# Optimization experiments

Hardware: AMD Instinct MI355X
Metric: run time of the kernel (lower is better)

The kernel has to match this reference:

```python
"""Hybrid bidirectional encoder trunk: 2 layers applied with shared weights to two request groups.

Layer 0 (even): pre-RMSNorm -> one combined input projection whose columns are split into
  mixer A (2-D neighbourhood attention, 8 heads x 64, learned per-head 2-D relative bias),
  mixer B (GQA 8 q heads / 2 kv heads x 64, per-head RMS-normalised q/k, 2-D axial rotary,
  dense bidirectional, swept in 128-query blocks) and a SiLU gate of width 1024; the two head
  groups are concatenated, multiplied by silu(gate), projected out, added to the residual.
Layer 1 (odd): pre-RMSNorm -> one combined input projection giving the MLA query latent, the
  compressed KV latent, the decoupled rotary key and a SiLU gate of width 1024; multi-head latent
  attention (16 heads, nope 64 + rope 32, v 64), gated, projected out, residual add.
Final RMSNorm.

Inputs : x_prompt (BATCH, SEQ, D_MODEL), x_sample (DEC_BATCH, DEC_SEQ, D_MODEL), weights.
Outputs: (y_prompt (BATCH, SEQ, D_MODEL), y_sample (DEC_BATCH, DEC_SEQ, D_MODEL)).
Token t sits at grid row t // GRID_W, column t % GRID_W; ROWS = seq_len // GRID_W.
"""
import jax, jax.numpy as jnp
from jax import lax

D_MODEL = 1024
BATCH = 8
SEQ = 4096
DEPTH = 2
DEC_BATCH = 2
DEC_SEQ = 16384

GRID_W = 64
HEAD_DIM = 64
A_HEADS = 8
NA_KH = 8
NA_KW = 16
B_HEADS = 8
B_KV_HEADS = 2
B_GROUP = B_HEADS // B_KV_HEADS
C_HEADS = 16
C_NOPE = 64
C_ROPE = 32
C_V = 64
C_Q_RANK = 384
C_KV_RANK = 256
ROPE_THETA = 10000.0
Q_BLOCK = 128
EPS = 1e-6
N_EVEN = (DEPTH + 1) // 2
N_ODD = DEPTH // 2

A_WIDTH = A_HEADS * HEAD_DIM
B_WIDTH = B_HEADS * HEAD_DIM
B_KV_WIDTH = B_KV_HEADS * HEAD_DIM
MIX0_WIDTH = A_WIDTH + B_WIDTH
IN0_WIDTH = 3 * A_WIDTH + B_WIDTH + 2 * B_KV_WIDTH + MIX0_WIDTH
C_QK_DIM = C_NOPE + C_ROPE
C_WIDTH = C_HEADS * C_V
IN1_WIDTH = C_Q_RANK + C_KV_RANK + C_ROPE + C_WIDTH


def rms_norm(x, g):
    xf = x.astype(jnp.float32)
    y = xf * lax.rsqrt(jnp.mean(xf * xf, axis=-1, keepdims=True) + EPS)
    return (y * g.astype(jnp.float32)).astype(x.dtype)


def axial_angles(n_tok, rot_dim):
    """cos/sin of shape (n_tok, rot_dim // 2): first half of the rotation pairs use the
    grid row, second half the grid column."""
    n_freq = rot_dim // 4
    inv = ROPE_THETA ** (-jnp.arange(n_freq, dtype=jnp.float32) / n_freq)
    t = jnp.arange(n_tok, dtype=jnp.int32)
    row = (t // GRID_W).astype(jnp.float32)
    col = (t % GRID_W).astype(jnp.float32)
    ang = jnp.concatenate([row[:, None] * inv[None], col[:, None] * inv[None]], axis=-1)
    return jnp.cos(ang), jnp.sin(ang)


def apply_rope(x, cos, sin):
    """x: (..., S, rot_dim); rotates pairs (i, i + rot_dim/2)."""
    h = x.shape[-1] // 2
    x1 = x[..., :h].astype(jnp.float32)
    x2 = x[..., h:].astype(jnp.float32)
    return jnp.concatenate([x1 * cos - x2 * sin, x1 * sin + x2 * cos], axis=-1).astype(x.dtype)


def heads(t, n_heads, d):
    b, s, _ = t.shape
    return t.reshape(b, s, n_heads, d).transpose(0, 2, 1, 3)


def merge_heads(t):
    b, h, s, d = t.shape
    return t.transpose(0, 2, 1, 3).reshape(b, s, h * d)


def neighbourhood_attention(q, k, v, rpb):
    """2-D neighbourhood attention. q,k,v: (b, h, S, d); rpb: (h, 2*NA_KH-1, 2*NA_KW-1).
    Each query attends to a min(NA_KH, ROWS) x NA_KW window clamped inside the grid.
    Keys/values are gathered per query grid row."""
    b, h, s, d = q.shape
    rows = s // GRID_W
    kh = min(NA_KH, rows)
    kw = NA_KW
    qg = q.reshape(b, h, rows, GRID_W, d)
    kg = k.reshape(b, h, rows, GRID_W, d)
    vg = v.reshape(b, h, rows, GRID_W, d)
    col = jnp.arange(GRID_W, dtype=jnp.int32)
    col_start = jnp.clip(col - kw // 2, 0, GRID_W - kw)
    col_idx = col_start[:, None] + jnp.arange(kw, dtype=jnp.int32)[None]
    col_off = col_idx - col[:, None]
    row_start = jnp.clip(jnp.arange(rows, dtype=jnp.int32) - kh // 2, 0, rows - kh)
    scale = d ** -0.5

    def one_row(args):
        r, rs = args
        qr = lax.dynamic_index_in_dim(qg, r, axis=2, keepdims=False)
        kb = lax.dynamic_slice_in_dim(kg, rs, kh, axis=2)
        vb = lax.dynamic_slice_in_dim(vg, rs, kh, axis=2)
        kwin = kb[:, :, :, col_idx]
        vwin = vb[:, :, :, col_idx]
        row_off = rs + jnp.arange(kh, dtype=jnp.int32) - r
        bias = rpb[:, row_off[:, None, None] + NA_KH - 1,
                   col_off[None] + NA_KW - 1]
        sc = jnp.einsum('bhwd,bhrwkd->bhwrk', qr, kwin).astype(jnp.float32) * scale
        sc = sc + bias.transpose(0, 2, 1, 3)[None].astype(jnp.float32)
        p = jax.nn.softmax(sc.reshape(b, h, GRID_W, kh * kw), axis=-1)
        p = p.reshape(b, h, GRID_W, kh, kw).astype(v.dtype)
        return jnp.einsum('bhwrk,bhrwkd->bhwd', p, vwin)

    out = lax.map(one_row, (jnp.arange(rows, dtype=jnp.int32), row_start))
    return out.transpose(1, 2, 0, 3, 4).reshape(b, h, s, d)


def block_attention(q, k, v, scale):
    """Dense bidirectional attention swept over 128-query blocks.
    q: (b, hk, g, S, dk); k: (b, hk, S, dk); v: (b, hk, S, dv) -> (b, hk, g, S, dv)."""
    b, hk, g, s, dk = q.shape
    dv = v.shape[-1]
    nb = s // Q_BLOCK
    qb = q.reshape(b, hk, g, nb, Q_BLOCK, dk).transpose(3, 0, 1, 2, 4, 5)

    def one_block(qi):
        sc = jnp.einsum('bkgqd,bksd->bkgqs', qi, k).astype(jnp.float32) * scale
        p = jax.nn.softmax(sc, axis=-1).astype(v.dtype)
        return jnp.einsum('bkgqs,bksd->bkgqd', p, v)

    out = lax.map(one_block, qb)
    return out.transpose(1, 2, 3, 0, 4, 5).reshape(b, hk, g, s, dv)


def layer_even(x, g_norm, w_in, rpb, qn_g, kn_g, w_out):
    """Parallel head groups: neighbourhood attention (A) + axial-rotary GQA (B), SiLU gated."""
    b, s, _ = x.shape
    h = rms_norm(x, g_norm)
    proj = h @ w_in
    o1 = A_WIDTH
    o2 = 2 * A_WIDTH
    o3 = 3 * A_WIDTH
    o4 = o3 + B_WIDTH
    o5 = o4 + B_KV_WIDTH
    o6 = o5 + B_KV_WIDTH
    qa, ka, va, qb, kb, vb, gate = jnp.split(proj, [o1, o2, o3, o4, o5, o6], axis=-1)
    out_a = neighbourhood_attention(heads(qa, A_HEADS, HEAD_DIM), heads(ka, A_HEADS, HEAD_DIM),
                                    heads(va, A_HEADS, HEAD_DIM), rpb)
    cos, sin = axial_angles(s, HEAD_DIM)
    qh = apply_rope(rms_norm(heads(qb, B_HEADS, HEAD_DIM), qn_g), cos, sin)
    kh = apply_rope(rms_norm(heads(kb, B_KV_HEADS, HEAD_DIM), kn_g), cos, sin)
    vh = heads(vb, B_KV_HEADS, HEAD_DIM)
    qh = qh.reshape(b, B_KV_HEADS, B_GROUP, s, HEAD_DIM)
    out_b = block_attention(qh, kh, vh, HEAD_DIM ** -0.5).reshape(b, B_HEADS, s, HEAD_DIM)
    mixed = jnp.concatenate([merge_heads(out_a), merge_heads(out_b)], axis=-1)
    return x + (mixed * jax.nn.silu(gate)) @ w_out


def layer_odd(x, g_norm, w_in, qlat_g, kvlat_g, w_uq, w_ukv, w_out):
    """Multi-head latent attention with decoupled axial-rotary key, SiLU gated."""
    b, s, _ = x.shape
    h = rms_norm(x, g_norm)
    proj = h @ w_in
    cq, ckv, k_rope, gate = jnp.split(
        proj, [C_Q_RANK, C_Q_RANK + C_KV_RANK, C_Q_RANK + C_KV_RANK + C_ROPE], axis=-1)
    q = heads(rms_norm(cq, qlat_g) @ w_uq, C_HEADS, C_QK_DIM)
    kv = heads(rms_norm(ckv, kvlat_g) @ w_ukv, C_HEADS, C_NOPE + C_V)
    q_nope, q_rope = q[..., :C_NOPE], q[..., C_NOPE:]
    k_nope, v = kv[..., :C_NOPE], kv[..., C_NOPE:]
    cos, sin = axial_angles(s, C_ROPE)
    q_rope = apply_rope(q_rope, cos, sin)
    k_r = apply_rope(k_rope[:, None], cos, sin)
    k = jnp.concatenate([k_nope, jnp.broadcast_to(k_r, (b, C_HEADS, s, C_ROPE))], axis=-1)
    qf = jnp.concatenate([q_nope, q_rope], axis=-1)[:, :, None]
    out = block_attention(qf, k, v, C_QK_DIM ** -0.5)[:, :, 0]
    mixed = merge_heads(out)
    return x + (mixed * jax.nn.silu(gate)) @ w_out


def trunk(x, norm_e, w_in_e, rpb_a, qnorm_b, knorm_b, w_out_e,
          norm_o, w_in_o, qlat_g, kvlat_g, w_uq, w_ukv, w_out_o, norm_f):
    for layer in range(DEPTH):
        i = layer // 2
        if layer % 2 == 0:
            x = layer_even(x, norm_e[i], w_in_e[i], rpb_a[i], qnorm_b[i], knorm_b[i], w_out_e[i])
        else:
            x = layer_odd(x, norm_o[i], w_in_o[i], qlat_g[i], kvlat_g[i], w_uq[i], w_ukv[i],
                          w_out_o[i])
    return rms_norm(x, norm_f)


def setup_inputs(seed: int = 0) -> dict:
    key = jax.random.key(seed)
    ks = jax.random.split(key, 18)

    def nrm(k, shape, fan_in):
        return jax.random.normal(k, shape, jnp.float32) * (fan_in ** -0.5)

    def gain(k, shape):
        return 1.0 + 0.01 * jax.random.normal(k, shape, jnp.float32)

    return {
        "x_prompt": jax.random.normal(ks[0], (BATCH, SEQ, D_MODEL), jnp.float32),
        "x_sample": jax.random.normal(ks[1], (DEC_BATCH, DEC_SEQ, D_MODEL), jnp.float32),
        "norm_e": gain(ks[2], (N_EVEN, D_MODEL)),
        "w_in_e": nrm(ks[3], (N_EVEN, D_MODEL, IN0_WIDTH), D_MODEL),
        "rpb_a": 0.1 * jax.random.normal(ks[4], (N_EVEN, A_HEADS, 2 * NA_KH - 1, 2 * NA_KW - 1),
                                         jnp.float32),
        "qnorm_b": gain(ks[5], (N_EVEN, HEAD_DIM)),
        "knorm_b": gain(ks[6], (N_EVEN, HEAD_DIM)),
        "w_out_e": nrm(ks[7], (N_EVEN, MIX0_WIDTH, D_MODEL), MIX0_WIDTH),
        "norm_o": gain(ks[8], (N_ODD, D_MODEL)),
        "w_in_o": nrm(ks[9], (N_ODD, D_MODEL, IN1_WIDTH), D_MODEL),
        "qlat_g": gain(ks[10], (N_ODD, C_Q_RANK)),
        "kvlat_g": gain(ks[11], (N_ODD, C_KV_RANK)),
        "w_uq": nrm(ks[12], (N_ODD, C_Q_RANK, C_HEADS * C_QK_DIM), C_Q_RANK),
        "w_ukv": nrm(ks[13], (N_ODD, C_KV_RANK, C_HEADS * (C_NOPE + C_V)), C_KV_RANK),
        "w_out_o": nrm(ks[14], (N_ODD, C_WIDTH, D_MODEL), C_WIDTH),
        "norm_f": gain(ks[15], (D_MODEL,)),
    }


def reference(x_prompt, x_sample, norm_e, w_in_e, rpb_a, qnorm_b, knorm_b, w_out_e,
              norm_o, w_in_o, qlat_g, kvlat_g, w_uq, w_ukv, w_out_o, norm_f):
    y_prompt = trunk(x_prompt, norm_e, w_in_e, rpb_a, qnorm_b, knorm_b, w_out_e,
                     norm_o, w_in_o, qlat_g, kvlat_g, w_uq, w_ukv, w_out_o, norm_f)
    y_sample = trunk(x_sample, norm_e, w_in_e, rpb_a, qnorm_b, knorm_b, w_out_e,
                     norm_o, w_in_o, qlat_g, kvlat_g, w_uq, w_ukv, w_out_o, norm_f)
    return (y_prompt, y_sample)
```

## Files before the change

### kernel.hip

```cpp
#include <hip/hip_runtime.h>
#include <hip/hip_cooperative_groups.h>
#include <cstdio>
namespace cg = cooperative_groups;

typedef unsigned short bf16_t;
using bf16x8 = __attribute__((ext_vector_type(8))) short;
using f32x16 = __attribute__((ext_vector_type(16))) float;
typedef __bf16 bf2_t __attribute__((ext_vector_type(2)));
typedef float f2_t __attribute__((ext_vector_type(2)));
typedef unsigned u32x4 __attribute__((ext_vector_type(4)));
#define DI __device__ __forceinline__
#define MFMA(a, b, c) __builtin_amdgcn_mfma_f32_32x32x16_bf16((a), (b), (c), 0, 0, 0)

#ifndef PHASE_MASK
#define PHASE_MASK 0xFFFF
#endif
#define PH(n) if ((PHASE_MASK >> (n)) & 1)
static constexpr size_t MiB = 1ull << 20;
static constexpr float LOG2E = 1.4426950408889634f;
static constexpr float LOG2_THETA = 13.287712379549449f;

DI unsigned pk2(float a, float b) { f2_t v = {a, b}; bf2_t o = __builtin_convertvector(v, bf2_t); return __builtin_bit_cast(unsigned, o); }
DI float bflo(unsigned u) { return __uint_as_float(u << 16); }
DI float bfhi(unsigned u) { return __uint_as_float(u & 0xffff0000u); }
// ... 262 lines not shown
        const float osc = isq ? 0.125f * LOG2E : 1.f;
#pragma unroll
        for (int m = 0; m < 2; ++m) {
          f32x4 o1, o2;
#pragma unroll
          for (int j = 0; j < 4; ++j) {
            const int d1 = m * 16 + fq * 4 + j;
            const float x1 = a[m][n][j] * rs * gsrc[d1], x2 = a[m + 2][n][j] * rs * gsrc[d1 + 32];
            const float inv = fexp2(-(float)(d1 & 15) * (LOG2_THETA / 16.f));
            const float ang = (m == 0 ? frow : fcol) * inv;
            const float c = __cosf(ang), sn = __sinf(ang);
            o1[j] = (x1 * c - x2 * sn) * osc; o2[j] = (x1 * sn + x2 * c) * osc;
          }
          stg_rm4(stg, tl, m * 16 + fq * 4, o1, 1.f); stg_rm4(stg, tl, 32 + m * 16 + fq * 4, o2, 1.f);
        }
      } else {
#pragma unroll
        for (int m = 0; m < 4; ++m) {
          f32x4 o;
#pragma unroll
          for (int j = 0; j < 4; ++j) o[j] = silu(a[m][n][j]);
          stg_rm4(stg, tl, m * 16 + fq * 4, o, 1.f);
        }
      }
    }
    stg_sync();
    if (cb < 512) copy_out<8>(stg, (bf16_t*)(ws + WS_QA) + (size_t)nb * 512 + cb, 512, lane);
    else if (cb < 1024) copy_out<8>(stg, (bf16_t*)(ws + WS_KA) + (size_t)nb * 512 + (cb - 512), 512, lane);
    else if (cb < 1536) copy_out_t(stg, (bf16_t*)(ws + WS_VAT) + (size_t)tb * 512 + (size_t)(cb - 1024) * S + s0, S, lane);
    else if (cb < 2048) copy_out<8>(stg, (bf16_t*)(ws + WS_QB) + (size_t)nb * 512 + (cb - 1536), 512, lane);
    else if (cb < 2176) copy_out<8>(stg, (bf16_t*)(ws + WS_KB) + (size_t)nb * 128 + (cb - 2048), 128, lane);
    else if (cb < 2304) copy_out_t(stg, (bf16_t*)(ws + WS_VBT) + (size_t)tb * 128 + (size_t)(cb - 2176) * S + s0, S, lane);
    else copy_out<8>(stg, (bf16_t*)(ws + WS_G0) + (size_t)nb * 1024 + (cb - 2304), 1024, lane);
    stg_sync();
  }
};

struct Epi1 {
  char* ws;
  DI void operator()(f32x4 (&a)[4][2], int cb, int nb, int fr, int fq, char* stgc) const {
    bf16_t* stg = (bf16_t*)stgc;
    const int lane = fr + 16 * fq;
    if (cb >= 672 && cb < 768) return;
#pragma unroll
    for (int n = 0; n < 2; ++n) {
      const int tl = n * 16 + fr;
#pragma unroll
      for (int m = 0; m < 4; ++m) {
        if (cb < 768) stg_rm4(stg, tl, m * 16 + fq * 4, a[m][n], 1.f);
        else {
          f32x4 o;
#pragma unroll
          for (int j = 0; j < 4; ++j) o[j] = silu(a[m][n][j]);
          stg_rm4(stg, tl, m * 16 + fq * 4, o, 1.f);
        }
      }
    }
    stg_sync();
    if (cb == 640) copy_out<4>(stg, (bf16_t*)(ws + WS_LAT) + (size_t)nb * 672 + 640, 672, lane);
    else if (cb < 640) copy_out<8>(stg, (bf16_t*)(ws + WS_LAT) + (size_t)nb * 672 + cb, 672, lane);
    else copy_out<8>(stg, (bf16_t*)(ws + WS_G1) + (size_t)nb * 1024 + (cb - 768), 1024, lane);
    stg_sync();
  }
};

struct EpiUQ {
  char* ws; int gb;
  DI void operator()(f32x4 (&a)[4][2], int cb, int nb, int fr, int fq, char* stgc) const {
    bf16_t* stg = (bf16_t*)stgc;
    const int lane = fr + 16 * fq;
    const float osc = 0.10206207261596577f * LOG2E;
    int tb, S; seq_of(nb, tb, S);
#pragma unroll
    for (int n = 0; n < 2; ++n) {
      const int tl = n * 16 + fr;
      const int s = nb - tb + tl;
      const float frow = (float)(s >> 6), fcol = (float)(s & 63);
#pragma unroll
      for (int mp = 0; mp < 2; ++mp) {
        const int c32 = cb + 32 * mp;
        if ((c32 % 96) == 64) {
          f32x4 o1, o2;
#pragma unroll
          for (int j = 0; j < 4; ++j) {
            const int p = fq * 4 + j;
            const float inv = fexp2(-(float)(p & 7) * (LOG2_THETA / 8.f));
            const float ang = (p < 8 ? frow : fcol) * inv;
            const float c = __cosf(ang), sn = __sinf(ang);
            const float x1 = a[2 * mp][n][j], x2 = a[2 * mp + 1][n][j];
            o1[j] = x1 * c - x2 * sn; o2[j] = x1 * sn + x2 * c;
          }
          stg_rm4(stg, tl, 32 * mp + fq * 4, o1, osc); stg_rm4(stg, tl, 32 * mp + 16 + fq * 4, o2, osc);
        } else {
          stg_rm4(stg, tl, 32 * mp + fq * 4, a[2 * mp][n], osc); stg_rm4(stg, tl, 32 * mp + 16 + fq * 4, a[2 * mp + 1][n], osc);
        }
      }
    }
    stg_sync();
    copy_out<8>(stg, (bf16_t*)(ws + WS_QC) + (size_t)(nb - gb) * 1536 + cb, 1536, lane);
    stg_sync();
  }
};

struct EpiUKV {
  char* ws; int gb;
  DI void operator()(f32x4 (&a)[4][2], int cb, int nb, int fr, int fq, char* stgc) const {
    bf16_t* stg = (bf16_t*)stgc;
    const int lane = fr + 16 * fq;
    const int head = cb >> 7;
    int tb, S; seq_of(nb, tb, S);
    const bool isv = (cb & 64) != 0;
#pragma unroll
    for (int n = 0; n < 2; ++n) {
      const int tl = n * 16 + fr;
#pragma unroll
      for (int m = 0; m < 4; ++m) {
        if (!isv) stg_rm4(stg, tl, m * 16 + fq * 4, a[m][n], 1.f);
        else stg_tr4(stg, tl, m * 16 + fq * 4, a[m][n]);
      }
    }
    stg_sync();
    if (!isv) copy_out<8>(stg, (bf16_t*)(ws + WS_KN) + (size_t)(nb - gb) * 1024 + head * 64, 1024, lane);
    else copy_out_t(stg, (bf16_t*)(ws + WS_VT) + (size_t)(tb - gb) * 1024 + (size_t)head * 64 * S + (nb - tb), S, lane);
    stg_sync();
  }
};

struct EpiOut {
  const float* xp; const float* xs; float* out; int layer;
  DI void operator()(f32x4 (&a)[4][2], int cb, int nb, int fr, int fq, char* stgc) const {
    float* stg = (float*)stgc;
    const int lane = fr + 16 * fq;
#pragma unroll
    for (int n = 0; n < 2; ++n) {
      const int tl = n * 16 + fr;
#pragma unroll
      for (int m = 0; m < 4; ++m) *(f32x4*)(stg + tl * 68 + m * 16 + fq * 4) = a[m][n];
    }
    stg_sync();
    const float* res = layer == 0 ? (nb < 32768 ? xp + (size_t)nb * 1024 : xs + (size_t)(nb - 32768) * 1024) : out + (size_t)nb * 1024;
    float* dst = out + (size_t)nb * 1024;
#pragma unroll
    for (int j = 0; j < 8; ++j) {
      const int row = (lane >> 4) + 4 * j, c4 = (lane & 15) * 4;
      float4 v = *(const float4*)(stg + row * 68 + c4);
      const float4 rv = *(const float4*)(res + (size_t)row * 1024 + cb + c4);
      v.x += rv.x; v.y += rv.y; v.z += rv.z; v.w += rv.w;
      *(float4*)(dst + (size_t)row * 1024 + cb + c4) = v;
    }
    stg_sync();
  }
};

template <int MODE>
DI void attn_item(const bf16_t* __restrict__ Q, int ldq, const bf16_t* __restrict__ Kp, int ldk, const bf16_t* __restrict__ Kr,
                  const bf16_t* __restrict__ VT, int S, int tile0, int ntiles, bf16_t* __restrict__ G,
                  const float* __restrict__ rpb_h, int R0, int rows, char* smem) {
  constexpr int DQK = MODE == 2 ? 96 : 64;
  constexpr int NKS = DQK / 16;
  constexpr int KLD = DQK + 8;
  constexpr int NKC = MODE == 2 ? 2 : 1;
  constexpr int STAGE = 64 * 104 * 2 + 64 * 72 * 2;
  int tid = threadIdx.x;
  asm volatile("" : "+v"(tid));
  const int lane = tid & 63, w = tid >> 6, r = lane & 31, h = lane >> 5;
  const int pi_r = (r & 0x13) | ((r & 8) >> 1) | ((r & 4) << 1);

  bf16x8 qf[NKS];
  {
    const bf16_t* qp = Q + (size_t)(32 * w + r) * ldq + 8 * h;
#pragma unroll
    for (int ks = 0; ks < NKS; ++ks) qf[ks] = *(const bf16x8*)(qp + 16 * ks);
  }
  int rw = 0, rs = 0, qc = 0, cs = 0;
  if (MODE == 0) {
    rw = R0 + (w >> 1);
    rs = min(max(rw - 4, 0), rows - 8);
    qc = 32 * (w & 1) + r;
    cs = min(max(qc - 8, 0), 48);
  }
  f32x16 O0, O1;
#pragma unroll
  for (int i = 0; i < 16; ++i) { O0[i] = 0.f; O1[i] = 0.f; }
  float l = 0.f, m = 0.f;
  bool first = true, mzero = true;

  const bf16_t* kp[NKC]; const bf16_t* vp[1];
  int krow[NKC], kcol[NKC]; long kstep[NKC];
#pragma unroll
  for (int i = 0; i < NKC; ++i) {
    const int c = i == 0 ? tid : 512 + (tid & 255);
    if (MODE == 2) {
      const int row = c / 12, kc = c - 12 * row;
      krow[i] = row; kcol[i] = kc * 8;
      kp[i] = kc < 8 ? Kp + (size_t)(tile0 * 64 + row) * ldk + kc * 8 : Kr + (size_t)(tile0 * 64 + row) * 672 + (kc - 8) * 8;
      kstep[i] = kc < 8 ? (long)64 * ldk : (long)64 * 672;
    } else {
      const int row = c >> 3, kc = c & 7;
      krow[i] = row; kcol[i] = kc * 8;
      kp[i] = Kp + (size_t)(tile0 * 64 + row) * ldk + kc * 8;
      kstep[i] = (long)64 * ldk;
    }
  }
  { const int d = tid >> 3, kc = tid & 7; vp[0] = VT + (size_t)d * S + tile0 * 64 + kc * 8; }

  u32x4 kregA[NKC], vregA[1], kregB[NKC], vregB[1];
  auto prefetch = [&](u32x4 (&kreg)[NKC], u32x4 (&vreg)[1], bool adv) {
#pragma unroll
    for (int i = 0; i < NKC; ++i) { kreg[i] = *(const u32x4*)kp[i]; kp[i] += adv ? kstep[i] : 0; }
#pragma unroll
    for (int i = 0; i < 1; ++i) { vreg[i] = *(const u32x4*)vp[i]; vp[i] += adv ? 64 : 0; }
  };
  auto stage_write = [&](char* st, u32x4 (&kreg)[NKC], u32x4 (&vreg)[1]) {
    bf16_t(*wK)[KLD] = (bf16_t(*)[KLD])st;
    bf16_t(*wV)[72] = (bf16_t(*)[72])(st + 64 * 104 * 2);
#pragma unroll
    for (int i = 0; i < NKC; ++i) *(u32x4*)&wK[krow[i]][kcol[i]] = kreg[i];
    { const int d = tid >> 3, kc = tid & 7; *(u32x4*)&wV[d][kc * 8] = vreg[0]; }
  };
  __syncthreads();
  prefetch(kregA, vregA, ntiles > 1);
  prefetch(kregB, vregB, ntiles > 2);
  stage_write(smem, kregA, vregA);
  __syncthreads();
  auto compute = [&](int tile, const char* st) {
    if (MODE != 0 || (tile >= rs && tile < rs + 8)) {
      const bf16_t(*sK)[KLD] = (const bf16_t(*)[KLD])st;
      const bf16_t(*sV)[72] = (const bf16_t(*)[72])(st + 64 * 104 * 2);
      f32x16 s0, s1;
#pragma unroll
      for (int i = 0; i < 16; ++i) { s0[i] = 0.f; s1[i] = 0.f; }
      bf16x8 ka[NKS][2];
#pragma unroll
      for (int ks = 0; ks < NKS; ++ks) {
        ka[ks][0] = *(const bf16x8*)&sK[pi_r][16 * ks + 8 * h];
        ka[ks][1] = *(const bf16x8*)&sK[32 + pi_r][16 * ks + 8 * h];
      }
#pragma unroll
      for (int ks = 0; ks < NKS; ++ks) {
        s0 = MFMA(ka[ks][0], qf[ks], s0);
        s1 = MFMA(ka[ks][1], qf[ks], s1);
      }
      bf16x8 va[4][2];
#pragma unroll
      for (int sp = 0; sp < 4; ++sp) {
        va[sp][0] = *(const bf16x8*)&sV[r][16 * sp + 8 * h];
        va[sp][1] = *(const bf16x8*)&sV[32 + r][16 * sp + 8 * h];
      }
      if (MODE == 0) {
        int mb = 8 * h - cs;
        asm volatile("" : "+v"(mb));
        const float* bp = rpb_h + (tile - rw + 7) * 128 + (8 * h - qc + 63);
#pragma unroll
        for (int i = 0; i < 16; ++i) {
          const int ci = 16 * (i >> 3) + (i & 7);
          const float b0 = bp[ci], b1 = bp[ci + 32];
          s0[i] = ((unsigned)(mb + ci) < 16u) ? s0[i] + b0 : -1e30f;
          s1[i] = ((unsigned)(mb + ci + 32) < 16u) ? s1[i] + b1 : -1e30f;
        }
      }
      bf16x8 pf[4]; float psum;
      auto expsum = [&](float mm) {
        float ps0 = 0.f, ps1 = 0.f;
        u32x4 u0, u1, u2, u3;
#define EP(dst, sv, j) { const float a_ = fexp2(sv[j] - mm), b_ = fexp2(sv[j + 1] - mm); ps0 = (ps0 + a_) + b_; dst = pk2(a_, b_); }
        EP(u0.x, s0, 0) EP(u0.y, s0, 2) EP(u0.z, s0, 4) EP(u0.w, s0, 6)
        EP(u1.x, s0, 8) EP(u1.y, s0, 10) EP(u1.z, s0, 12) EP(u1.w, s0, 14)
        EP(u2.x, s1, 0) EP(u2.y, s1, 2) EP(u2.z, s1, 4) EP(u2.w, s1, 6)
        EP(u3.x, s1, 8) EP(u3.y, s1, 10) EP(u3.z, s1, 12) EP(u3.w, s1, 14)
#undef EP
        pf[0] = __builtin_bit_cast(bf16x8, u0); pf[1] = __builtin_bit_cast(bf16x8, u1);
        pf[2] = __builtin_bit_cast(bf16x8, u2); pf[3] = __builtin_bit_cast(bf16x8, u3);
        psum = ps0 + ps1;
      };
      if (mzero) expsum(0.f); else expsum(m);
      if (__any((psum > 1.15e18f) || (first && psum < 8.7e-19f))) {
        float tmax = fmaxf(s0[0], s1[0]);
#pragma unroll
        for (int i = 1; i < 16; ++i) tmax = fmaxf(tmax, fmaxf(s0[i], s1[i]));
        tmax = fmaxf(tmax, __shfl_xor(tmax, 32));
        const float mn = first ? tmax : fmaxf(m, tmax);
        const float alpha = first ? 1.f : fexp2(m - mn);
        m = mn; mzero = false;
        l *= alpha;
#pragma unroll
        for (int i = 0; i < 16; ++i) { O0[i] *= alpha; O1[i] *= alpha; }
        expsum(m);
      }
      first = false;
      l += psum;
#pragma unroll
      for (int sp = 0; sp < 4; ++sp) {
        O0 = MFMA(va[sp][0], pf[sp], O0);
        O1 = MFMA(va[sp][1], pf[sp], O1);
      }
    }
  };
  for (int tt = 0; tt < ntiles; tt += 2) {
    prefetch(kregA, vregA, tt + 3 < ntiles);
    compute(tile0 + tt, smem);
    stage_write(smem + STAGE, kregB, vregB);
    __syncthreads();
    if (tt + 1 < ntiles) {
      prefetch(kregB, vregB, tt + 4 < ntiles);
      compute(tile0 + tt + 1, smem + STAGE);
      stage_write(smem, kregA, vregA);
      __syncthreads();
    }
  }
  l += __shfl_xor(l, 32);
  const float il = 1.f / l;
  bf16_t* gp = G + (size_t)(32 * w + r) * 1024;
#pragma unroll
  for (int g = 0; g < 4; ++g) {
    {
      bf16_t* p = gp + 8 * g + 4 * h;
      uint2 gv = *(const uint2*)p;
      store4(p, O0[4 * g] * il * bflo(gv.x), O0[4 * g + 1] * il * bfhi(gv.x), O0[4 * g + 2] * il * bflo(gv.y), O0[4 * g + 3] * il * bfhi(gv.y));
    }
    {
      bf16_t* p = gp + 32 + 8 * g + 4 * h;
      uint2 gv = *(const uint2*)p;
      store4(p, O1[4 * g] * il * bflo(gv.x), O1[4 * g + 1] * il * bfhi(gv.x), O1[4 * g + 2] * il * bflo(gv.y), O1[4 * g + 3] * il * bfhi(gv.y));
    }
  }
}

__global__ void __launch_bounds__(512) mega(Params p) {
  cg::grid_group grid = cg::this_grid();
  __shared__ __attribute__((aligned(16))) char smem[147456];
  const int nw = gridDim.x * 8;
#define IDS() int tid = threadIdx.x; asm volatile("" : "+v"(tid)); const int lane = tid & 63, wave = tid >> 6, gw = blockIdx.x * 8 + wave; (void)lane; (void)wave; (void)gw;
  char* ws = p.ws;
  const int vb = (gridDim.x & 7) == 0 ? (int)(blockIdx.x & 7) * (int)(gridDim.x >> 3) + (int)(blockIdx.x >> 3) : (int)blockIdx.x;

  PH(0) {
    IDS()
    for (int it = blockIdx.x; it < 4080; it += gridDim.x) {
      int i = it;
      float* tile = (float*)smem;
      if (i < 1664) { transpose_tile(p.w_in_e, 3328, (i / 104) * 64, (i % 104) * 32, (bf16_t*)(ws + WS_WT0), 1024, (i % 104) * 32, tile); continue; }
      i -= 1664;
      if (i < 512) { transpose_tile(p.w_out_e, 1024, (i / 32) * 64, (i % 32) * 32, (bf16_t*)(ws + WS_WTO0), 1024, (i % 32) * 32, tile); continue; }
      i -= 512;
      if (i < 848) { const int n0 = (i % 53) * 32; transpose_tile(p.w_in_o, 1696, (i / 53) * 64, n0, (bf16_t*)(ws + WS_WT1), 1024, n0 < 672 ? n0 : n0 + 96, tile); continue; }
      i -= 848;
      if (i < 288) { transpose_tile(p.w_uq, 1536, (i / 48) * 64, (i % 48) * 32, (bf16_t*)(ws + WS_WTUQ), 384, (i % 48) * 32, tile); continue; }
      i -= 288;
      if (i < 256) { transpose_tile(p.w_ukv, 2048, (i / 64) * 64, (i % 64) * 32, (bf16_t*)(ws + WS_WTUKV), 256, (i % 64) * 32, tile); continue; }
      i -= 256;
      transpose_tile(p.w_out_o, 1024, (i / 32) * 64, (i % 32) * 32, (bf16_t*)(ws + WS_WTO1), 1024, (i % 32) * 32, tile);
    }
    for (int i = blockIdx.x * 512 + tid; i < 96 * 1024 / 8; i += gridDim.x * 512) {
      uint4 z; z.x = z.y = z.z = z.w = 0u;
      *(uint4*)((bf16_t*)(ws + WS_WT1) + (size_t)672 * 1024 + (size_t)i * 8) = z;
    }
    for (int i = blockIdx.x * 512 + tid; i < 8 * 15 * 128; i += gridDim.x * 512) {
      const int j = i & 127, hd = i >> 7, off = j - 48;
      ((float*)(ws + WS_TAB))[i] = (off >= 0 && off <= 30) ? p.rpb[hd * 31 + off] * LOG2E : 0.f;
    }
    bf16_t* hb0 = (bf16_t*)p.out;
    for (int t = gw; t < 32768; t += nw)
      rmsnorm_2rows_bf16(p.xp + (size_t)t * 1024, p.xs + (size_t)t * 1024, p.norm_e, hb0 + (size_t)t * 1024, hb0 + (size_t)(t + 32768) * 1024, lane);
  }
  grid.sync();

  PH(1) {
    Epi0 epi{ws, p.qn, p.kn};
    for (int tile = vb; tile < 256 * 13; tile += gridDim.x)
      gemm_tile((const bf16_t*)p.out, 1024, (const bf16_t*)(ws + WS_WT0), 1024, (tile / 13) * 256, (tile % 13) * 256, smem, epi);
  }
  grid.sync();

  PH(2) for (int item = vb; item < 4096; item += gridDim.x) {
    if (item < 2048) {
      int seqtb, S, head, qb;
      if (item < 1024) { const int sq = item >> 9; head = (item >> 6) & 7; qb = item & 63; S = 16384; seqtb = 32768 + sq * 16384; }
      else { const int it = item - 1024; const int sq = it >> 7; head = (it >> 4) & 7; qb = it & 15; S = 4096; seqtb = sq * 4096; }
      const int kvh = head >> 2;
      attn_item<1>((const bf16_t*)(ws + WS_QB) + (size_t)(seqtb + qb * 256) * 512 + head * 64, 512,
                   (const bf16_t*)(ws + WS_KB) + (size_t)seqtb * 128 + kvh * 64, 128, nullptr,
                   (const bf16_t*)(ws + WS_VBT) + (size_t)seqtb * 128 + (size_t)kvh * 64 * S, S, 0, S / 64,
                   (bf16_t*)(ws + WS_G0) + (size_t)(seqtb + qb * 256) * 1024 + 512 + head * 64, nullptr, 0, 0, smem);
    } else {
      const int it = item - 2048;
      const int rq = it >> 3, head = it & 7;
      const int q0 = rq * 256;
      int tb, S; seq_of(q0, tb, S);
      const int rows = S >> 6, R0 = (q0 - tb) >> 6;
      const int rsA = min(max(R0 - 4, 0), rows - 8), rsB = min(max(R0 + 3 - 4, 0), rows - 8);
      attn_item<0>((const bf16_t*)(ws + WS_QA) + (size_t)q0 * 512 + head * 64, 512,
                   (const bf16_t*)(ws + WS_KA) + (size_t)tb * 512 + head * 64, 512, nullptr,
                   (const bf16_t*)(ws + WS_VAT) + (size_t)tb * 512 + (size_t)head * 64 * S, S, rsA, rsB + 8 - rsA,
                   (bf16_t*)(ws + WS_G0) + (size_t)q0 * 1024 + head * 64, (const float*)(ws + WS_TAB) + head * 15 * 128, R0, rows, smem);
    }
  }
  grid.sync();

  PH(3) {
    EpiOut epi{p.xp, p.xs, p.out, 0};
    for (int tile = vb; tile < 256 * 4; tile += gridDim.x)
      gemm_tile((const bf16_t*)(ws + WS_G0), 1024, (const bf16_t*)(ws + WS_WTO0), 1024, (tile >> 2) * 256, (tile & 3) * 256, smem, epi);
  }
  grid.sync();

  PH(4) { IDS() for (int t = gw; t < 32768; t += nw)
    rmsnorm_2rows_bf16(p.out + (size_t)t * 1024, p.out + (size_t)(t + 32768) * 1024, p.norm_o, (bf16_t*)(ws + WS_HB1) + (size_t)t * 1024, (bf16_t*)(ws + WS_HB1) + (size_t)(t + 32768) * 1024, lane);
  }
  grid.sync();

  PH(5) {
    Epi1 epi{ws};
    for (int tile = vb; tile < 256 * 7; tile += gridDim.x)
      gemm_tile((const bf16_t*)(ws + WS_HB1), 1024, (const bf16_t*)(ws + WS_WT1), 1024, (tile / 7) * 256, (tile % 7) * 256, smem, epi);
  }
  grid.sync();

  PH(6) { IDS() for (int t = gw; t < 65536; t += nw) {
    bf16_t* row = (bf16_t*)(ws + WS_LAT) + (size_t)t * 672;
    unsigned cq[3], ckv[2];
    float s1 = 0.f, s2 = 0.f;
#pragma unroll
    for (int j = 0; j < 3; ++j) { cq[j] = *(const unsigned*)(row + 2 * lane + 128 * j); const float a = bflo(cq[j]), b = bfhi(cq[j]); s1 += a * a + b * b; }
#pragma unroll
    for (int j = 0; j < 2; ++j) { ckv[j] = *(const unsigned*)(row + 384 + 2 * lane + 128 * j); const float a = bflo(ckv[j]), b = bfhi(ckv[j]); s2 += a * a + b * b; }
#pragma unroll
    for (int o = 32; o > 0; o >>= 1) { s1 += __shfl_xor(s1, o); s2 += __shfl_xor(s2, o); }
    const float r1 = rsqrtf(s1 * (1.f / 384.f) + 1e-6f), r2 = rsqrtf(s2 * (1.f / 256.f) + 1e-6f);
#pragma unroll
    for (int j = 0; j < 3; ++j) { const int c = 2 * lane + 128 * j; *(unsigned*)(row + c) = pk2(bflo(cq[j]) * r1 * p.qlat_g[c], bfhi(cq[j]) * r1 * p.qlat_g[c + 1]); }
#pragma unroll
    for (int j = 0; j < 2; ++j) { const int c = 2 * lane + 128 * j; *(unsigned*)(row + 384 + c) = pk2(bflo(ckv[j]) * r2 * p.kvlat_g[c], bfhi(ckv[j]) * r2 * p.kvlat_g[c + 1]); }
    if (lane < 16) {
      int tb, S; seq_of(t, tb, S);
      const int s = t - tb;
      const float x1 = bflo((unsigned)row[640 + lane]), x2 = bflo((unsigned)row[656 + lane]);
      const float inv = fexp2(-(float)(lane & 7) * (LOG2_THETA / 8.f));
      const float ang = (lane < 8 ? (float)(s >> 6) : (float)(s & 63)) * inv;
      const float c = __cosf(ang), sn = __sinf(ang);
      row[640 + lane] = (bf16_t)(pk2(x1 * c - x2 * sn, 0.f) & 0xffffu);
      row[656 + lane] = (bf16_t)(pk2(x1 * sn + x2 * c, 0.f) & 0xffffu);
    }
  } }
  grid.sync();

#pragma unroll 1
  for (int g = 0; g < 2; ++g) {
    const int gb = g * 32768;
    PH(7) {
      EpiUQ eq{ws, gb};
      EpiUKV ekv{ws, gb};
      for (int tile = vb; tile < 128 * 14; tile += gridDim.x) {
        const int tt = tile / 14, ct = tile % 14;
        if (ct < 6) gemm_tile((const bf16_t*)(ws + WS_LAT), 672, (const bf16_t*)(ws + WS_WTUQ), 384, gb + tt * 256, ct * 256, smem, eq);
        else gemm_tile((const bf16_t*)(ws + WS_LAT) + 384, 672, (const bf16_t*)(ws + WS_WTUKV), 256, gb + tt * 256, (ct - 6) * 256, smem, ekv);
      }
    }
    grid.sync();
    PH(8) for (int item = vb; item < 2048; item += gridDim.x) {
      int seqtb, S, head, qb;
      if (g == 0) { const int sq = item >> 8; head = (item >> 4) & 15; qb = item & 15; S = 4096; seqtb = sq * 4096; }
      else { const int sq = item >> 10; head = (item >> 6) & 15; qb = item & 63; S = 16384; seqtb = 32768 + sq * 16384; }
      attn_item<2>((const bf16_t*)(ws + WS_QC) + (size_t)(seqtb - gb + qb * 256) * 1536 + head * 96, 1536,
                   (const bf16_t*)(ws + WS_KN) + (size_t)(seqtb - gb) * 1024 + head * 64, 1024,
                   (const bf16_t*)(ws + WS_LAT) + (size_t)seqtb * 672 + 640,
                   (const bf16_t*)(ws + WS_VT) + (size_t)(seqtb - gb) * 1024 + (size_t)head * 64 * S, S, 0, S / 64,
                   (bf16_t*)(ws + WS_G1) + (size_t)(seqtb + qb * 256) * 1024 + head * 64, nullptr, 0, 0, smem);
    }
    grid.sync();
  }

  PH(9) {
    EpiOut epi{p.xp, p.xs, p.out, 1};
    for (int tile = vb; tile < 256 * 4; tile += gridDim.x)
      gemm_tile((const bf16_t*)(ws + WS_G1), 1024, (const bf16_t*)(ws + WS_WTO1), 1024, (tile >> 2) * 256, (tile & 3) * 256, smem, epi);
  }
// ... 33 lines not shown
```

Measured before the change: 7.698 ms.

## Switch attention inner loop from 32x32x16 to 16x16x32 MFMA tiles

Reworks the shared attention routine to use 16x16x32 bf16 MFMAs. Each wave now holds two 16-query sub-blocks with separate running max and sum instead of one 32-wide block. Shared-memory strides and the V staging layout change to fit the new fragment shapes, and the pre-loop order of stage write and second prefetch is swapped. The aim is a cheaper softmax/PV data layout and fewer permute tricks, at the cost of more MFMA instructions, more LDS reads and extra per-row reductions.

```diff
diff --git a/kernel.hip b/kernel.hip
--- a/kernel.hip
+++ b/kernel.hip
@@ -438,40 +438,44 @@
   }
 };
 
+#define MFMA16(a, b, c) __builtin_amdgcn_mfma_f32_16x16x32_bf16((a), (b), (c), 0, 0, 0)
 template <int MODE>
 DI void attn_item(const bf16_t* __restrict__ Q, int ldq, const bf16_t* __restrict__ Kp, int ldk, const bf16_t* __restrict__ Kr,
                   const bf16_t* __restrict__ VT, int S, int tile0, int ntiles, bf16_t* __restrict__ G,
                   const float* __restrict__ rpb_h, int R0, int rows, char* smem) {
   constexpr int DQK = MODE == 2 ? 96 : 64;
-  constexpr int NKS = DQK / 16;
-  constexpr int KLD = DQK + 8;
+  constexpr int NK2 = DQK / 32;
+  constexpr int KLD = MODE == 2 ? 112 : 80;
+  constexpr int VLD = 80;
   constexpr int NKC = MODE == 2 ? 2 : 1;
-  constexpr int STAGE = 64 * 104 * 2 + 64 * 72 * 2;
+  constexpr int KBYTES = 64 * 112 * 2;
+  constexpr int STAGE = KBYTES + 64 * VLD * 2;
   int tid = threadIdx.x;
   asm volatile("" : "+v"(tid));
-  const int lane = tid & 63, w = tid >> 6, r = lane & 31, h = lane >> 5;
-  const int pi_r = (r & 0x13) | ((r & 8) >> 1) | ((r & 4) << 1);
-
-  bf16x8 qf[NKS];
-  {
-    const bf16_t* qp = Q + (size_t)(32 * w + r) * ldq + 8 * h;
-#pragma unroll
-    for (int ks = 0; ks < NKS; ++ks) qf[ks] = *(const bf16x8*)(qp + 16 * ks);
-  }
-  int rw = 0, rs = 0, qc = 0, cs = 0;
+  const int lane = tid & 63, w = tid >> 6, i16 = lane & 15, quad = lane >> 4;
+
+  bf16x8 qf[2][NK2];
+#pragma unroll
+  for (int qb = 0; qb < 2; ++qb)
+#pragma unroll
+    for (int ks = 0; ks < NK2; ++ks) qf[qb][ks] = *(const bf16x8*)(Q + (size_t)(32 * w + 16 * qb + i16) * ldq + 32 * ks + 8 * quad);
+  int rw = 0, rs = 0, qc0 = 0, cs0 = 0, cs1 = 0;
   if (MODE == 0) {
     rw = R0 + (w >> 1);
     rs = min(max(rw - 4, 0), rows - 8);
-    qc = 32 * (w & 1) + r;
-    cs = min(max(qc - 8, 0), 48);
-  }
-  f32x16 O0, O1;
-#pragma unroll
-  for (int i = 0; i < 16; ++i) { O0[i] = 0.f; O1[i] = 0.f; }
-  float l = 0.f, m = 0.f;
+    qc0 = 32 * (w & 1) + i16;
+    cs0 = min(max(qc0 - 8, 0), 48);
+    cs1 = min(max(qc0 + 16 - 8, 0), 48);
+  }
+  f32x4 O[4][2];
+#pragma unroll
+  for (int db = 0; db < 4; ++db)
+#pragma unroll
+    for (int qb = 0; qb < 2; ++qb) { O[db][qb][0] = 0.f; O[db][qb][1] = 0.f; O[db][qb][2] = 0.f; O[db][qb][3] = 0.f; }
+  float l0 = 0.f, l1 = 0.f, m0 = 0.f, m1 = 0.f;
   bool first = true, mzero = true;
 
-  const bf16_t* kp[NKC]; const bf16_t* vp[1];
+  const bf16_t* kp[NKC]; const bf16_t* vp;
   int krow[NKC], kcol[NKC]; long kstep[NKC];
 #pragma unroll
   for (int i = 0; i < NKC; ++i) {
@@ -488,98 +492,110 @@
       kstep[i] = (long)64 * ldk;
     }
   }
-  { const int d = tid >> 3, kc = tid & 7; vp[0] = VT + (size_t)d * S + tile0 * 64 + kc * 8; }
+  const int vd = tid >> 3, vkc = tid & 7;
+  vp = VT + (size_t)vd * S + tile0 * 64 + vkc * 8;
+  const int vc4 = vkc & 3;
+  const int vcol = 32 * (vkc >> 2) + (vc4 < 2 ? 16 * vc4 : 16 * (vc4 - 2) + 4);
 
   u32x4 kregA[NKC], vregA[1], kregB[NKC], vregB[1];
   auto prefetch = [&](u32x4 (&kreg)[NKC], u32x4 (&vreg)[1], bool adv) {
 #pragma unroll
     for (int i = 0; i < NKC; ++i) { kreg[i] = *(const u32x4*)kp[i]; kp[i] += adv ? kstep[i] : 0; }
-#pragma unroll
-    for (int i = 0; i < 1; ++i) { vreg[i] = *(const u32x4*)vp[i]; vp[i] += adv ? 64 : 0; }
+    vreg[0] = *(const u32x4*)vp; vp += adv ? 64 : 0;
   };
   auto stage_write = [&](char* st, u32x4 (&kreg)[NKC], u32x4 (&vreg)[1]) {
     bf16_t(*wK)[KLD] = (bf16_t(*)[KLD])st;
-    bf16_t(*wV)[72] = (bf16_t(*)[72])(st + 64 * 104 * 2);
+    bf16_t(*wV)[VLD] = (bf16_t(*)[VLD])(st + KBYTES);
 #pragma unroll
     for (int i = 0; i < NKC; ++i) *(u32x4*)&wK[krow[i]][kcol[i]] = kreg[i];
-    { const int d = tid >> 3, kc = tid & 7; *(u32x4*)&wV[d][kc * 8] = vreg[0]; }
+    uint2 lo; lo.x = vreg[0].x; lo.y = vreg[0].y;
+    uint2 hi; hi.x = vreg[0].z; hi.y = vreg[0].w;
+    *(uint2*)&wV[vd][vcol] = lo;
+    *(uint2*)&wV[vd][vcol + 8] = hi;
   };
   __syncthreads();
   prefetch(kregA, vregA, ntiles > 1);
+  stage_write(smem, kregA, vregA);
   prefetch(kregB, vregB, ntiles > 2);
-  stage_write(smem, kregA, vregA);
   __syncthreads();
   auto compute = [&](int tile, const char* st) {
     if (MODE != 0 || (tile >= rs && tile < rs + 8)) {
       const bf16_t(*sK)[KLD] = (const bf16_t(*)[KLD])st;
-      const bf16_t(*sV)[72] = (const bf16_t(*)[72])(st + 64 * 104 * 2);
-      f32x16 s0, s1;
-#pragma unroll
-      for (int i = 0; i < 16; ++i) { s0[i] = 0.f; s1[i] = 0.f; }
-      bf16x8 ka[NKS][2];
-#pragma unroll
-      for (int ks = 0; ks < NKS; ++ks) {
-        ka[ks][0] = *(const bf16x8*)&sK[pi_r][16 * ks + 8 * h];
-        ka[ks][1] = *(const bf16x8*)&sK[32 + pi_r][16 * ks + 8 * h];
+      const bf16_t(*sV)[VLD] = (const bf16_t(*)[VLD])(st + KBYTES);
+      f32x4 s[4][2];
+#pragma unroll
+      for (int kb = 0; kb < 4; ++kb)
+#pragma unroll
+        for (int qb = 0; qb < 2; ++qb) { s[kb][qb][0] = 0.f; s[kb][qb][1] = 0.f; s[kb][qb][2] = 0.f; s[kb][qb][3] = 0.f; }
+#pragma unroll
+      for (int ks = 0; ks < NK2; ++ks)
+#pragma unroll
+        for (int kb = 0; kb < 4; ++kb) {
+          const bf16x8 a = *(const bf16x8*)&sK[16 * kb + i16][32 * ks + 8 * quad];
+          s[kb][0] = MFMA16(a, qf[0][ks], s[kb][0]);
+          s[kb][1] = MFMA16(a, qf[1][ks], s[kb][1]);
+        }
+      bf16x8 va[2][4];
+#pragma unroll
+      for (int s2 = 0; s2 < 2; ++s2)
+#pragma unroll
+        for (int db = 0; db < 4; ++db) va[s2][db] = *(const bf16x8*)&sV[16 * db + i16][32 * s2 + 8 * quad];
+      if (MODE == 0) {
+        int mb0 = 4 * quad - cs0, mb1 = 4 * quad - cs1;
+        asm volatile("" : "+v"(mb0), "+v"(mb1));
+        const float* bp0 = rpb_h + (tile - rw + 7) * 128 + (4 * quad - qc0 + 63);
+        const float* bp1 = bp0 - 16;
+#pragma unroll
+        for (int kb = 0; kb < 4; ++kb)
+#pragma unroll
+          for (int j = 0; j < 4; ++j) {
+            const int ci = 16 * kb + j;
+            const float b0 = bp0[ci], b1 = bp1[ci];
+            s[kb][0][j] = ((unsigned)(mb0 + ci) < 16u) ? s[kb][0][j] + b0 : -1e30f;
+            s[kb][1][j] = ((unsigned)(mb1 + ci) < 16u) ? s[kb][1][j] + b1 : -1e30f;
+          }
       }
-#pragma unroll
-      for (int ks = 0; ks < NKS; ++ks) {
-        s0 = MFMA(ka[ks][0], qf[ks], s0);
-        s1 = MFMA(ka[ks][1], qf[ks], s1);
-      }
-      bf16x8 va[4][2];
-#pragma unroll
-      for (int sp = 0; sp < 4; ++sp) {
-        va[sp][0] = *(const bf16x8*)&sV[r][16 * sp + 8 * h];
-        va[sp][1] = *(const bf16x8*)&sV[32 + r][16 * sp + 8 * h];
-      }
-      if (MODE == 0) {
-        int mb = 8 * h - cs;
-        asm volatile("" : "+v"(mb));
-        const float* bp = rpb_h + (tile - rw + 7) * 128 + (8 * h - qc + 63);
-#pragma unroll
-        for (int i = 0; i < 16; ++i) {
-          const int ci = 16 * (i >> 3) + (i & 7);
-          const float b0 = bp[ci], b1 = bp[ci + 32];
-          s0[i] = ((unsigned)(mb + ci) < 16u) ? s0[i] + b0 : -1e30f;
-          s1[i] = ((unsigned)(mb + ci + 32) < 16u) ? s1[i] + b1 : -1e30f;
-        }
-      }
-      bf16x8 pf[4]; float psum;
-      auto expsum = [&](float mm) {
-        float ps0 = 0.f, ps1 = 0.f;
-        u32x4 u0, u1, u2, u3;
-#define EP(dst, sv, j) { const float a_ = fexp2(sv[j] - mm), b_ = fexp2(sv[j + 1] - mm); ps0 = (ps0 + a_) + b_; dst = pk2(a_, b_); }
-        EP(u0.x, s0, 0) EP(u0.y, s0, 2) EP(u0.z, s0, 4) EP(u0.w, s0, 6)
-        EP(u1.x, s0, 8) EP(u1.y, s0, 10) EP(u1.z, s0, 12) EP(u1.w, s0, 14)
-        EP(u2.x, s1, 0) EP(u2.y, s1, 2) EP(u2.z, s1, 4) EP(u2.w, s1, 6)
-        EP(u3.x, s1, 8) EP(u3.y, s1, 10) EP(u3.z, s1, 12) EP(u3.w, s1, 14)
-#undef EP
-        pf[0] = __builtin_bit_cast(bf16x8, u0); pf[1] = __builtin_bit_cast(bf16x8, u1);
-        pf[2] = __builtin_bit_cast(bf16x8, u2); pf[3] = __builtin_bit_cast(bf16x8, u3);
-        psum = ps0 + ps1;
+      bf16x8 pf[2][2]; float ps0, ps1;
+      auto expsum = [&](float mm0, float mm1) {
+        float a0 = 0.f, a1 = 0.f;
+        u32x4 u00, u01, u10, u11;
+#define EPQ(dlo, dhi, kb, qb, mm, acc_) { const float e0 = fexp2(s[kb][qb][0] - mm), e1 = fexp2(s[kb][qb][1] - mm), e2 = fexp2(s[kb][qb][2] - mm), e3 = fexp2(s[kb][qb][3] - mm); \
+          acc_ = (((acc_ + e0) + e1) + e2) + e3; dlo = pk2(e0, e1); dhi = pk2(e2, e3); }
+        EPQ(u00.x, u00.y, 0, 0, mm0, a0) EPQ(u00.z, u00.w, 1, 0, mm0, a0) EPQ(u10.x, u10.y, 2, 0, mm0, a0) EPQ(u10.z, u10.w, 3, 0, mm0, a0)
+        EPQ(u01.x, u01.y, 0, 1, mm1, a1) EPQ(u01.z, u01.w, 1, 1, mm1, a1) EPQ(u11.x, u11.y, 2, 1, mm1, a1) EPQ(u11.z, u11.w, 3, 1, mm1, a1)
+#undef EPQ
+        pf[0][0] = __builtin_bit_cast(bf16x8, u00); pf[0][1] = __builtin_bit_cast(bf16x8, u01);
+        pf[1][0] = __builtin_bit_cast(bf16x8, u10); pf[1][1] = __builtin_bit_cast(bf16x8, u11);
+        ps0 = a0; ps1 = a1;
       };
-      if (mzero) expsum(0.f); else expsum(m);
-      if (__any((psum > 1.15e18f) || (first && psum < 8.7e-19f))) {
-        float tmax = fmaxf(s0[0], s1[0]);
-#pragma unroll
-        for (int i = 1; i < 16; ++i) tmax = fmaxf(tmax, fmaxf(s0[i], s1[i]));
-        tmax = fmaxf(tmax, __shfl_xor(tmax, 32));
-        const float mn = first ? tmax : fmaxf(m, tmax);
-        const float alpha = first ? 1.f : fexp2(m - mn);
-        m = mn; mzero = false;
-        l *= alpha;
-#pragma unroll
-        for (int i = 0; i < 16; ++i) { O0[i] *= alpha; O1[i] *= alpha; }
-        expsum(m);
+      if (mzero) expsum(0.f, 0.f); else expsum(m0, m1);
+      if (__any((ps0 > 1.15e18f) || (ps1 > 1.15e18f) || (first && (ps0 < 8.7e-19f || ps1 < 8.7e-19f)))) {
+        float t0 = s[0][0][0], t1 = s[0][1][0];
+#pragma unroll
+        for (int kb = 0; kb < 4; ++kb)
+#pragma unroll
+          for (int j = 0; j < 4; ++j) { t0 = fmaxf(t0, s[kb][0][j]); t1 = fmaxf(t1, s[kb][1][j]); }
+        t0 = fmaxf(t0, __shfl_xor(t0, 16)); t0 = fmaxf(t0, __shfl_xor(t0, 32));
+        t1 = fmaxf(t1, __shfl_xor(t1, 16)); t1 = fmaxf(t1, __shfl_xor(t1, 32));
+        const float n0 = first ? t0 : fmaxf(m0, t0), n1 = first ? t1 : fmaxf(m1, t1);
+        const float al0 = first ? 1.f : fexp2(m0 - n0), al1 = first ? 1.f : fexp2(m1 - n1);
+        m0 = n0; m1 = n1; mzero = false;
+        l0 *= al0; l1 *= al1;
+#pragma unroll
+        for (int db = 0; db < 4; ++db)
+#pragma unroll
+          for (int j = 0; j < 4; ++j) { O[db][0][j] *= al0; O[db][1][j] *= al1; }
+        expsum(m0, m1);
       }
       first = false;
-      l += psum;
-#pragma unroll
-      for (int sp = 0; sp < 4; ++sp) {
-        O0 = MFMA(va[sp][0], pf[sp], O0);
-        O1 = MFMA(va[sp][1], pf[sp], O1);
-      }
+      l0 += ps0; l1 += ps1;
+#pragma unroll
+      for (int s2 = 0; s2 < 2; ++s2)
+#pragma unroll
+        for (int db = 0; db < 4; ++db) {
+          O[db][0] = MFMA16(va[s2][db], pf[s2][0], O[db][0]);
+          O[db][1] = MFMA16(va[s2][db], pf[s2][1], O[db][1]);
+        }
     }
   };
   for (int tt = 0; tt < ntiles; tt += 2) {
@@ -594,20 +610,18 @@
       __syncthreads();
     }
   }
-  l += __shfl_xor(l, 32);
-  const float il = 1.f / l;
-  bf16_t* gp = G + (size_t)(32 * w + r) * 1024;
-#pragma unroll
-  for (int g = 0; g < 4; ++g) {
-    {
-      bf16_t* p = gp + 8 * g + 4 * h;
-      uint2 gv = *(const uint2*)p;
-      store4(p, O0[4 * g] * il * bflo(gv.x), O0[4 * g + 1] * il * bfhi(gv.x), O0[4 * g + 2] * il * bflo(gv.y), O0[4 * g + 3] * il * bfhi(gv.y));
-    }
-    {
-      bf16_t* p = gp + 32 + 8 * g + 4 * h;
-      uint2 gv = *(const uint2*)p;
-      store4(p, O1[4 * g] * il * bflo(gv.x), O1[4 * g + 1] * il * bfhi(gv.x), O1[4 * g + 2] * il * bflo(gv.y), O1[4 * g + 3] * il * bfhi(gv.y));
+  l0 += __shfl_xor(l0, 16); l0 += __shfl_xor(l0, 32);
+  l1 += __shfl_xor(l1, 16); l1 += __shfl_xor(l1, 32);
+  const float il0 = 1.f / l0, il1 = 1.f / l1;
+#pragma unroll
+  for (int qb = 0; qb < 2; ++qb) {
+    const float il = qb == 0 ? il0 : il1;
+    bf16_t* gp = G + (size_t)(32 * w + 16 * qb + i16) * 1024 + 4 * quad;
+#pragma unroll
+    for (int db = 0; db < 4; ++db) {
+      bf16_t* p = gp + 16 * db;
+      const uint2 gv = *(const uint2*)p;
+      store4(p, O[db][qb][0] * il * bflo(gv.x), O[db][qb][1] * il * bfhi(gv.x), O[db][qb][2] * il * bflo(gv.y), O[db][qb][3] * il * bfhi(gv.y));
     }
   }
 }
```

Measured after the change: 7.560 ms. About the same (-1.8%).
